# Optimization experiments

Measured on AMD Instinct MI355X. Metric: run time of the kernel, lower is better.

Reference implementation:

```python
"""One layer of a hybrid bidirectional encoder trunk (parallel head groups, Hymba-style),
applied with the same weights to two request groups.

Inputs:  x_prompt (BATCH, SEQ, D_MODEL), x_sample (DEC_BATCH, DEC_SEQ, D_MODEL),
         mem_prompt (BATCH, MEM_TOKENS, D_MODEL), mem_sample (DEC_BATCH, MEM_TOKENS, D_MODEL),
         plus layer weights stacked over DEPTH.
Outputs: (y_prompt (BATCH, SEQ, D_MODEL), y_sample (DEC_BATCH, DEC_SEQ, D_MODEL)).

Per layer:
  h = x + W_out [ NA(q_a,k_a,v_a) || DiffAttn(rope(q_b), rope(k_b), v_b) ],  [q_a..v_b] = RMSNorm(x) W_in
  h = h + MemCrossAttn(RMSNorm(h), RMSNorm(mem))
  h = h + SwiGLU(RMSNorm(h))
followed by one final RMSNorm.
"""
import math
import jax, jax.numpy as jnp
from jax import lax
import numpy as np

D_MODEL = 2048
BATCH = 2
SEQ = 16384
DEPTH = 1
DEC_BATCH = 4
DEC_SEQ = 4096

GRID_W = 64
NA_HEADS = 8
NA_HD = 128
NA_WIN_ROWS = 8
NA_WIN_COLS = 16
DIFF_HEADS = 8
DIFF_DK = 64
DIFF_DV = 2 * DIFF_DK
Q_BLOCK = 128
ROPE_THETA = 10000.0
MEM_TOKENS = 256
MEM_HEADS = 4
MEM_HD = D_MODEL // MEM_HEADS
D_FF = ((8 * D_MODEL // 3 + 255) // 256) * 256
NA_W = NA_HEADS * NA_HD
DIFF_QK_W = DIFF_HEADS * 2 * DIFF_DK
DIFF_V_W = DIFF_HEADS * DIFF_DV
MIX_W = NA_W + DIFF_V_W
IN_W = 3 * NA_W + 2 * DIFF_QK_W + DIFF_V_W
RMS_EPS = 1e-6
SUBLN_EPS = 1e-5


def rms_norm(x, g, eps=RMS_EPS):
    xf = x.astype(jnp.float32)
    y = xf * lax.rsqrt(jnp.mean(xf * xf, axis=-1, keepdims=True) + eps)
    return (y * g.astype(jnp.float32)).astype(x.dtype)


def rotary_tables(T):
    inv = 1.0 / (ROPE_THETA ** (jnp.arange(0, DIFF_DK, 2, dtype=jnp.float32) / DIFF_DK))
    ang = jnp.arange(T, dtype=jnp.float32)[:, None] * inv[None, :]
    ang = jnp.concatenate([ang, ang], axis=-1)
    return jnp.cos(ang), jnp.sin(ang)


def apply_rope(x, cos, sin):
    c = cos[None, :, None, None, :]
    s = sin[None, :, None, None, :]
    xf = x.astype(jnp.float32)
    x1, x2 = jnp.split(xf, 2, axis=-1)
    rot = jnp.concatenate([-x2, x1], axis=-1)
    return (xf * c + rot * s).astype(x.dtype)


def neighbourhood_attention(q, k, v, rpb):
    """2-D neighbourhood attention. q,k,v: (B, T, NA_HEADS, NA_HD); rpb: (NA_HEADS, 2*NA_WIN_ROWS-1, 2*NA_WIN_COLS-1)."""
    B, T = q.shape[0], q.shape[1]
    rows = T // GRID_W
    wr = min(NA_WIN_ROWS, rows)
    q4 = q.reshape(B, rows, GRID_W, NA_HEADS, NA_HD)
    k4 = k.reshape(B, rows, GRID_W, NA_HEADS, NA_HD)
    v4 = v.reshape(B, rows, GRID_W, NA_HEADS, NA_HD)
    col_start = np.clip(np.arange(GRID_W) - NA_WIN_COLS // 2, 0, GRID_W - NA_WIN_COLS)
    col_idx = col_start[:, None] + np.arange(NA_WIN_COLS)[None, :]
    dc_idx = col_idx - np.arange(GRID_W)[:, None] + (NA_WIN_COLS - 1)
    scale = NA_HD ** -0.5

    def row_block(r):
        rs = jnp.clip(r - wr // 2, 0, rows - wr)
        q_r = lax.dynamic_index_in_dim(q4, r, axis=1, keepdims=False)
        k_rows = lax.dynamic_slice_in_dim(k4, rs, wr, axis=1)
        v_rows = lax.dynamic_slice_in_dim(v4, rs, wr, axis=1)
        k_win = k_rows[:, :, col_idx]
        v_win = v_rows[:, :, col_idx]
        dr_idx = rs + jnp.arange(wr) - r + (NA_WIN_ROWS - 1)
        bias = rpb[:, dr_idx[None, :, None], dc_idx[:, None, :]]
        s = jnp.einsum('bchd,bicjhd->bhcij', q_r, k_win).astype(jnp.float32) * scale
        s = s + bias.astype(jnp.float32)[None]
        p = jax.nn.softmax(s.reshape(B, NA_HEADS, GRID_W, wr * NA_WIN_COLS), axis=-1)
        p = p.reshape(B, NA_HEADS, GRID_W, wr, NA_WIN_COLS).astype(v.dtype)
        return jnp.einsum('bhcij,bicjhd->bchd', p, v_win)

    out = lax.map(row_block, jnp.arange(rows, dtype=jnp.int32))
    return out.transpose(1, 0, 2, 3, 4).reshape(B, T, NA_W)


def differential_attention(q, k, v, lam, g_subln, lam_init):
    """q,k: (B, T, H, 2, DIFF_DK) (already rotated); v: (B, T, H, DIFF_DV)."""
    B, T = q.shape[0], q.shape[1]
    nblk = T // Q_BLOCK
    scale = DIFF_DK ** -0.5
    qb = q.reshape(B, nblk, Q_BLOCK, DIFF_HEADS, 2, DIFF_DK).transpose(1, 0, 2, 3, 4, 5)

    def q_block(qi):
        s = jnp.einsum('bqhsd,bkhsd->bhsqk', qi, k).astype(jnp.float32) * scale
        p = jax.nn.softmax(s, axis=-1)
        a = (p[:, :, 0] - lam * p[:, :, 1]).astype(v.dtype)
        return jnp.einsum('bhqk,bkhd->bqhd', a, v)

    o = lax.map(q_block, qb).transpose(1, 0, 2, 3, 4).reshape(B, T, DIFF_HEADS, DIFF_DV)
    o = rms_norm(o, g_subln, eps=SUBLN_EPS) * (1.0 - lam_init)
    return o.reshape(B, T, DIFF_V_W)


def memory_cross_attention(h, mem, g_x, g_mem, w_mq, w_mkv, w_mo):
    B, T = h.shape[0], h.shape[1]
    M = mem.shape[1]
    hn = rms_norm(h, g_x)
    mn = rms_norm(mem, g_mem)
    q = (hn @ w_mq).reshape(B, T, MEM_HEADS, MEM_HD)
    kv = mn @ w_mkv
    k = kv[..., :D_MODEL].reshape(B, M, MEM_HEADS, MEM_HD)
    v = kv[..., D_MODEL:].reshape(B, M, MEM_HEADS, MEM_HD)
    s = jnp.einsum('bqhd,bkhd->bhqk', q, k).astype(jnp.float32) * (MEM_HD ** -0.5)
    p = jax.nn.softmax(s, axis=-1).astype(v.dtype)
    o = jnp.einsum('bhqk,bkhd->bqhd', p, v).reshape(B, T, D_MODEL)
    return o @ w_mo


def swiglu_ffn(h, g_ffn, w_gate_up, w_down):
    hn = rms_norm(h, g_ffn)
    gu = hn @ w_gate_up
    gate, up = gu[..., :D_FF], gu[..., D_FF:]
    return (jax.nn.silu(gate) * up) @ w_down


def encoder_trunk(x, mem, g_mix, w_in, rpb, lam_q1, lam_k1, lam_q2, lam_k2, g_subln, w_out,
                  g_xattn, g_mem, w_mq, w_mkv, w_mo, g_ffn, w_gate_up, w_down, g_final):
    B, T = x.shape[0], x.shape[1]
    cos, sin = rotary_tables(T)
    splits = [NA_W, 2 * NA_W, 3 * NA_W, 3 * NA_W + DIFF_QK_W, 3 * NA_W + 2 * DIFF_QK_W]
    for l in range(DEPTH):
        lam_init = 0.8 - 0.6 * math.exp(-0.3 * l)
        xn = rms_norm(x, g_mix[l])
        proj = xn @ w_in[l]
        na_q, na_k, na_v, df_q, df_k, df_v = jnp.split(proj, splits, axis=-1)
        na_o = neighbourhood_attention(
            na_q.reshape(B, T, NA_HEADS, NA_HD),
            na_k.reshape(B, T, NA_HEADS, NA_HD),
            na_v.reshape(B, T, NA_HEADS, NA_HD), rpb[l])
        df_q = apply_rope(df_q.reshape(B, T, DIFF_HEADS, 2, DIFF_DK), cos, sin)
        df_k = apply_rope(df_k.reshape(B, T, DIFF_HEADS, 2, DIFF_DK), cos, sin)
        lam = (jnp.exp(jnp.sum(lam_q1[l].astype(jnp.float32) * lam_k1[l].astype(jnp.float32)))
               - jnp.exp(jnp.sum(lam_q2[l].astype(jnp.float32) * lam_k2[l].astype(jnp.float32)))
               + lam_init)
        df_o = differential_attention(df_q, df_k, df_v.reshape(B, T, DIFF_HEADS, DIFF_DV),
                                      lam, g_subln[l], lam_init)
        x = x + jnp.concatenate([na_o, df_o], axis=-1) @ w_out[l]
        x = x + memory_cross_attention(x, mem, g_xattn[l], g_mem[l], w_mq[l], w_mkv[l], w_mo[l])
        x = x + swiglu_ffn(x, g_ffn[l], w_gate_up[l], w_down[l])
    return rms_norm(x, g_final)


def setup_inputs(seed: int = 0) -> dict:
    key = jax.random.key(seed)
    ks = jax.random.split(key, 24)
    f32 = jnp.float32

    def w(k, shape, fan_in):
        return jax.random.normal(k, shape, f32) * (fan_in ** -0.5)

    def gain(k, shape):
        return 1.0 + 0.01 * jax.random.normal(k, shape, f32)

    return {
        "x_prompt": jax.random.normal(ks[0], (BATCH, SEQ, D_MODEL), f32),
        "x_sample": jax.random.normal(ks[1], (DEC_BATCH, DEC_SEQ, D_MODEL), f32),
        "mem_prompt": jax.random.normal(ks[2], (BATCH, MEM_TOKENS, D_MODEL), f32),
        "mem_sample": jax.random.normal(ks[3], (DEC_BATCH, MEM_TOKENS, D_MODEL), f32),
        "g_mix": gain(ks[4], (DEPTH, D_MODEL)),
        "w_in": w(ks[5], (DEPTH, D_MODEL, IN_W), D_MODEL),
        "rpb": 0.1 * jax.random.normal(ks[6], (DEPTH, NA_HEADS, 2 * NA_WIN_ROWS - 1, 2 * NA_WIN_COLS - 1), f32),
        "lam_q1": 0.1 * jax.random.normal(ks[7], (DEPTH, DIFF_DK), f32),
        "lam_k1": 0.1 * jax.random.normal(ks[8], (DEPTH, DIFF_DK), f32),
        "lam_q2": 0.1 * jax.random.normal(ks[9], (DEPTH, DIFF_DK), f32),
        "lam_k2": 0.1 * jax.random.normal(ks[10], (DEPTH, DIFF_DK), f32),
        "g_subln": gain(ks[11], (DEPTH, DIFF_DV)),
        "w_out": w(ks[12], (DEPTH, MIX_W, D_MODEL), MIX_W),
        "g_xattn": gain(ks[13], (DEPTH, D_MODEL)),
        "g_mem": gain(ks[14], (DEPTH, D_MODEL)),
        "w_mq": w(ks[15], (DEPTH, D_MODEL, D_MODEL), D_MODEL),
        "w_mkv": w(ks[16], (DEPTH, D_MODEL, 2 * D_MODEL), D_MODEL),
        "w_mo": w(ks[17], (DEPTH, D_MODEL, D_MODEL), D_MODEL),
        "g_ffn": gain(ks[18], (DEPTH, D_MODEL)),
        "w_gate_up": w(ks[19], (DEPTH, D_MODEL, 2 * D_FF), D_MODEL),
        "w_down": w(ks[20], (DEPTH, D_FF, D_MODEL), D_FF),
        "g_final": gain(ks[21], (D_MODEL,)),
    }


def reference(x_prompt, x_sample, mem_prompt, mem_sample, g_mix, w_in, rpb, lam_q1, lam_k1,
              lam_q2, lam_k2, g_subln, w_out, g_xattn, g_mem, w_mq, w_mkv, w_mo, g_ffn,
              w_gate_up, w_down, g_final):
    y_prompt = encoder_trunk(x_prompt, mem_prompt, g_mix, w_in, rpb, lam_q1, lam_k1, lam_q2, lam_k2,
                             g_subln, w_out, g_xattn, g_mem, w_mq, w_mkv, w_mo, g_ffn,
                             w_gate_up, w_down, g_final)
    y_sample = encoder_trunk(x_sample, mem_sample, g_mix, w_in, rpb, lam_q1, lam_k1, lam_q2, lam_k2,
                             g_subln, w_out, g_xattn, g_mem, w_mq, w_mkv, w_mo, g_ffn,
                             w_gate_up, w_down, g_final)
    return (y_prompt, y_sample)
```

## Files before the change

### kernel.hip

```cpp
#include <hip/hip_runtime.h>
#include <hip/hip_cooperative_groups.h>
#include <cstdio>
#include <cstdint>
namespace cg = cooperative_groups;

#ifndef MK_MULTI
#define MK_MULTI 0
#endif

#define LAS __attribute__((address_space(3)))
typedef unsigned short bf16_t;
typedef short bf16x8 __attribute__((ext_vector_type(8)));
typedef short s16x4 __attribute__((ext_vector_type(4)));
typedef float f32x2 __attribute__((ext_vector_type(2)));
typedef float f32x4 __attribute__((ext_vector_type(4)));
typedef float f32x16 __attribute__((ext_vector_type(16)));
typedef unsigned u32x2 __attribute__((ext_vector_type(2)));
typedef unsigned u32x4 __attribute__((ext_vector_type(4)));

constexpr int DM = 2048, TP = 16384, TS = 4096, NP = 2 * TP, NS = 4 * TS, MT = NP + NS;
constexpr int INW = 6144, DFF = 5632, NGU = 2 * DFF, MEMT = 256, NMEM = 6 * MEMT, NSW = 1024;
constexpr float RMS_EPS = 1e-6f, SUBLN_EPS = 1e-5f, LOG2E = 1.4426950408889634f;
constexpr float NA_QS = 0.08838834764831845f * LOG2E, DF_QS = 0.125f * LOG2E, MEM_QS = 0.04419417382415922f * LOG2E;
constexpr float LAM_INIT = 0.2f;

constexpr size_t MiB = 1u << 20;
constexpr size_t WS_SS = 0, WS_RS0 = 6 * MiB, WS_ROPE = 7 * MiB, WS_WIN = 11 * MiB, WS_WOUT = 35 * MiB, WS_WMQ = 43 * MiB, WS_WMO = 51 * MiB,
                 WS_WMKV = 59 * MiB, WS_WGU = 75 * MiB, WS_WDN = 119 * MiB, WS_MN = 141 * MiB, WS_KB = 147 * MiB, WS_VB = 153 * MiB,
                 WS_WQK = 159 * MiB, WS_WVO = 183 * MiB, WS_O1 = 207 * MiB, WS_XB = 239 * MiB, WS_BIG = 431 * MiB, WS_END = 1007 * MiB;
constexpr size_t WS_BAR = 6 * MiB + 512 * 1024;
constexpr size_t WS_H1B = WS_BIG, WS_S = WS_BIG + 192 * MiB, WS_P = WS_BIG + 384 * MiB, WS_ACT = WS_BIG;

constexpr int LDS_BYTES = 147456, NTHREADS = 512;

__device__ __forceinline__ unsigned cvt_pk_bf16(float lo, float hi) { unsigned r; asm volatile("v_cvt_pk_bf16_f32 %0, %1, %2" : "=v"(r) : "v"(lo), "v"(hi)); return r; }
__device__ __forceinline__ unsigned f2bf(float f) { unsigned u = __builtin_bit_cast(unsigned, f); return (u + 0x7fffu + ((u >> 16) & 1u)) >> 16; }
__device__ __forceinline__ unsigned pk2(float lo, float hi) { return f2bf(lo) | (f2bf(hi) << 16); }
__device__ __forceinline__ float wave_sum(float v) {
#pragma unroll
    for (int o = 1; o < 64; o <<= 1) v += __shfl_xor(v, o);
    return v;
}
__device__ __forceinline__ float wave_max(float v) {
#pragma unroll
    for (int o = 1; o < 64; o <<= 1) v = fmaxf(v, __shfl_xor(v, o));
    return v;
}
__device__ __forceinline__ int tid_l(int widk) { int t; asm volatile("v_mbcnt_lo_u32_b32 %0, -1, 0\n\tv_mbcnt_hi_u32_b32 %0, -1, %0\n\tv_or_b32 %0, %1, %0" : "=&v"(t) : "s"(widk << 6)); return t; }
__device__ __forceinline__ void grid_barrier(unsigned* ctr, unsigned target, int tid) {
    asm volatile("s_waitcnt vmcnt(0) lgkmcnt(0)" ::: "memory");
    __syncthreads();
    if (tid == 0) {
        __builtin_amdgcn_fence(__ATOMIC_RELEASE, "agent");
        asm volatile("s_waitcnt vmcnt(0)" ::: "memory");
        (void)__hip_atomic_fetch_add(ctr, 1u, __ATOMIC_RELAXED, __HIP_MEMORY_SCOPE_AGENT);
        unsigned spins = 0;
        while (__hip_atomic_load(ctr, __ATOMIC_RELAXED, __HIP_MEMORY_SCOPE_AGENT) < target && ++spins < (1u << 22)) __builtin_amdgcn_s_sleep(2);
        __builtin_amdgcn_fence(__ATOMIC_ACQUIRE, "agent");
        asm volatile("s_waitcnt vmcnt(0)" ::: "memory");
    }
    __syncthreads();
}
__device__ __forceinline__ int batch_of_pm(int pm) { return pm < 128 ? (pm >> 6) : 2 + ((pm - 128) >> 4); }

namespace pg8 {
constexpr int BM = 256, BK = 64, HALF = 128, HTB = HALF * BK * 2, STAGE_BYTES = 8 * HTB, NXCD = 8, WGM = 8;
__host__ __device__ __forceinline__ int lds_byte(int r, int c) { const int st = (r >> 4) * 2 + (c >> 5), rr = r & 15, cc = c & 31, ob = rr * 64 + cc * 2; return st * 1024 + (ob ^ (((ob >> 9) & 1) << 5)); }
__host__ __device__ __forceinline__ void stage_rc(int b, int& R, int& C) { const int st = b / 1024, sb = b % 1024, swz = sb ^ (((sb >> 9) & 1) << 5); R = (st >> 1) * 16 + swz / 64; C = (st & 1) * 32 + (swz % 64) / 2; }
__host__ __device__ __forceinline__ int perm32(int rho) { const int n = rho >> 4, i = rho & 15; return 8 * (i >> 2) + 4 * n + (i & 3); }

struct Unit { int pm, pn, z; };

__device__ __forceinline__ void tile_decode(int wgid, int nM, int nN, int& pm, int& pn) {
    const int nwg = nM * nN;
    { const int q = nwg / NXCD, r = nwg % NXCD, xcd = wgid % NXCD, off = wgid / NXCD; wgid = (xcd < r ? xcd * (q + 1) : r * (q + 1) + (xcd - r) * q) + off; }
    const int nig = WGM * nN, gid = wgid / nig, fm = gid * WGM, gsz = (nM - fm) < WGM ? (nM - fm) : WGM;
    pm = fm + ((wgid % nig) % gsz); pn = (wgid % nig) / gsz;
}
struct Sched {
    const char *A0, *B0, *A1, *B1; int nM0, nN0, n0, nM1, n1; size_t tA, tB, bstride; int G, c;
    __device__ __forceinline__ bool next(int i, Unit& u) const {
        int L = i * G + c;
        if (L < n0) { tile_decode(L, nM0, nN0, u.pm, u.pn); u.z = 0; return true; }
        L -= n0; if (L < n1) { u.pm = L % nM1; u.pn = L / nM1; u.z = 1; return true; }
        return false;
    }
    __device__ __forceinline__ const char* abase(const Unit& u) const { return (u.z ? A1 : A0) + (size_t)u.pm * tA; }
    __device__ __forceinline__ const char* bbase(const Unit& u) const { return (u.z ? B1 : B0) + (size_t)u.pn * tB + (bstride ? (size_t)batch_of_pm(u.pm) * bstride : (size_t)0); }
};
struct PreSched {
    const char *Kb, *Vb, *Wmq, *Wmo; int G, c;
    __device__ __forceinline__ bool next(int i, Unit& u) const { const int L = i * G + c; if (L >= 384) return false; u.z = L / 8; const int t = L & 7; if (u.z < 24) { u.pm = 0; u.pn = t; } else { u.pm = t; u.pn = 0; } return true; }
    __device__ __forceinline__ const char* abase(const Unit& u) const { const int zz = u.z % 24, b = zz >> 2, h = zz & 3;
        return u.z < 24 ? Kb + ((size_t)(b * 256) * DM + h * 512) * 2 : Wmo + ((size_t)(u.pm * 256) * DM + h * 512) * 2; }
    __device__ __forceinline__ const char* bbase(const Unit& u) const { const int zz = u.z % 24, b = zz >> 2, h = zz & 3;
        return u.z < 24 ? Wmq + ((size_t)(u.pn * 256) * DM + h * 512) * 2 : Vb + ((size_t)(b * 256) * DM + h * 512) * 2; }
};

template <class Epi, class SchedT, bool ALIGN_EPI, bool SP2>
__device__ __forceinline__ void gemm_phase(LAS unsigned char* lds, const int widk, const int K, const int ld, const SchedT& S, const Epi& E) {
    const int tid = tid_l(widk), wid = __builtin_amdgcn_readfirstlane(tid >> 6), lane = tid & 63, wr = wid >> 2, wc = wid & 3, fr = lane & 15, fq = lane >> 4;
    const int nt = K / BK;
    unsigned voffA[2], voffB[2];
#pragma unroll
    for (int i = 0; i < 2; ++i) { int R, C; stage_rc(tid * 16 + i * 8192, R, C); const int Rb = Epi::PERM ? ((R & ~31) + perm32(R & 31)) : R;
        voffA[i] = (unsigned)(R * ld + C) * 2u; voffB[i] = (unsigned)(Rb * ld + C) * 2u; }
    const size_t kstep = (size_t)(BK * 2);
    const size_t hstep = (size_t)HALF * ld * 2;
    const unsigned ldsw = (unsigned)wid * 1024u;
    const int aoff = lds_byte(wr * 64 + fr, fq * 8), boff = lds_byte(wc * 32 + fr, fq * 8);
#define PG8_SA(b, h) (((b) * 2 + (h)) * HTB)
#define PG8_SB(b, h) ((4 + (b) * 2 + (h)) * HTB)
#define PG8_STAGE(bufoff, gbase, voff) do { _Pragma("unroll") for (int _i = 0; _i < 2; ++_i) \
        __builtin_amdgcn_global_load_lds((const unsigned*)((const char*)(gbase) + (voff)[_i]), (LAS unsigned*)(lds + (bufoff) + ldsw + _i * 8192), 16, 0, 0); } while (0)
#define PG8_LDA(dst, b, h) do { _Pragma("unroll") for (int m = 0; m < 4; ++m) _Pragma("unroll") for (int k = 0; k < 2; ++k) dst[m][k] = *(const LAS bf16x8*)(lds + PG8_SA(b, h) + aoff + m * 2048 + k * 1024); } while (0)
#define PG8_LDB(dst, b, h) do { _Pragma("unroll") for (int n = 0; n < 2; ++n) _Pragma("unroll") for (int k = 0; k < 2; ++k) dst[n][k] = *(const LAS bf16x8*)(lds + PG8_SB(b, h) + boff + n * 2048 + k * 1024); } while (0)
#define PG8_MMA(ai, bj, At, Bt) do { __builtin_amdgcn_s_setprio(1); _Pragma("unroll") for (int m = 0; m < 4; ++m) _Pragma("unroll") for (int n = 0; n < 2; ++n) _Pragma("unroll") for (int k = 0; k < 2; ++k) \
        acc[ai][bj][m][n] = __builtin_amdgcn_mfma_f32_16x16x32_bf16(Bt[n][k], At[m][k], acc[ai][bj][m][n], 0, 0, 0); __builtin_amdgcn_s_setprio(0); } while (0)
#define PG8_WAIT_V(n) asm volatile("s_waitcnt vmcnt(" #n ")" ::: "memory")
#define PG8_WAIT_L(n) asm volatile("s_waitcnt lgkmcnt(" #n ")" ::: "memory")
#define PG8_BAR __builtin_amdgcn_s_barrier()
#define PG8_SCHED __builtin_amdgcn_sched_barrier(0)
    Unit cur, nxt; int ui = 0;
    if (!S.next(0, cur)) return;
    f32x4 acc[2][2][4][2];
#pragma unroll
    for (int a = 0; a < 2; ++a)
#pragma unroll
        for (int b = 0; b < 2; ++b)
#pragma unroll
            for (int m = 0; m < 4; ++m)
#pragma unroll
                for (int n = 0; n < 2; ++n) acc[a][b][m][n] = (f32x4){0.f, 0.f, 0.f, 0.f};
    bf16x8 At[4][2], B0[2][2], B1[2][2];
    const char* cA = S.abase(cur); const char* cB = S.bbase(cur);
    if constexpr (SP2) {
        PG8_STAGE(PG8_SB(0, 0), cB, voffB); PG8_STAGE(PG8_SB(0, 1), cB + hstep, voffB); PG8_STAGE(PG8_SA(0, 0), cA, voffA); PG8_STAGE(PG8_SA(0, 1), cA + hstep, voffA);
        if (wr == 1) PG8_BAR;
        PG8_WAIT_V(2); PG8_BAR;
        PG8_STAGE(PG8_SB(1, 0), cB + kstep, voffB); PG8_STAGE(PG8_SA(1, 0), cA + kstep, voffA); PG8_STAGE(PG8_SB(1, 1), cB + hstep + kstep, voffB);
        PG8_WAIT_V(6); PG8_BAR;
    } else {
        PG8_STAGE(PG8_SB(0, 0), cB, voffB); PG8_STAGE(PG8_SA(0, 0), cA, voffA); PG8_STAGE(PG8_SB(0, 1), cB + hstep, voffB); PG8_STAGE(PG8_SA(0, 1), cA + hstep, voffA);
        if (wr == 1) PG8_BAR;
        PG8_WAIT_V(4); PG8_BAR;
        PG8_STAGE(PG8_SB(1, 0), cB + kstep, voffB); PG8_STAGE(PG8_SA(1, 0), cA + kstep, voffA); PG8_STAGE(PG8_SB(1, 1), cB + hstep + kstep, voffB);
        PG8_WAIT_V(6); PG8_BAR;
    }
    for (;;) {
// ... 85 lines not shown
                    for (int bj = 0; bj < 2; ++bj) { const f32x4 v0 = acc[ai][bj][m][0], v1 = acc[ai][bj][m][1]; u32x4 w;
                        w.x = cvt_pk_bf16(v0[0], v0[1]); w.y = cvt_pk_bf16(v0[2], v0[3]); w.z = cvt_pk_bf16(v1[0], v1[1]); w.w = cvt_pk_bf16(v1[2], v1[3]);
                        *(u32x4*)(rowp + bj * HALF) = w; } }
            return;
        }
        const int pn = u.pn; const bool rp = (pn >= 12 && pn < 20);
        const float sc = pn < 4 ? NA_QS : ((pn >= 12 && pn < 16) ? DF_QS : 1.0f);
        if (!rp) {
            bf16_t* base = proj + pn * BM + wc * 32 + 8 * fq;
#pragma unroll
            for (int ai = 0; ai < 2; ++ai)
#pragma unroll
                for (int m = 0; m < 4; ++m) { const int row = row0 + ai * HALF + m * 16; const float rr = rs0[row] * sc; bf16_t* rowp = base + (size_t)row * INW;
#pragma unroll
                    for (int bj = 0; bj < 2; ++bj) { const f32x4 v0 = acc[ai][bj][m][0] * rr, v1 = acc[ai][bj][m][1] * rr; u32x4 w;
                        w.x = cvt_pk_bf16(v0[0], v0[1]); w.y = cvt_pk_bf16(v0[2], v0[3]); w.z = cvt_pk_bf16(v1[0], v1[1]); w.w = cvt_pk_bf16(v1[2], v1[3]);
                        *(u32x4*)(rowp + bj * HALF) = w; } }
        } else {
            const int dd0 = 16 * (wc & 1) + 4 * fq;
            bf16_t* base = proj + pn * BM + (wc >> 1) * 64 + dd0;
#pragma unroll
            for (int ai = 0; ai < 2; ++ai)
#pragma unroll
                for (int m = 0; m < 4; ++m) { const int row = row0 + ai * HALF + m * 16; const float rr = rs0[row] * sc; bf16_t* rowp = base + (size_t)row * INW;
                    const int t = row < NP ? (row & (TP - 1)) : (row & (TS - 1));
                    const f32x4 cs0 = *(const f32x4*)(rope + (size_t)t * 32 + dd0), cs1 = *(const f32x4*)(rope + (size_t)t * 32 + dd0 + 2);
#pragma unroll
                    for (int bj = 0; bj < 2; ++bj) { const f32x4 x1 = acc[ai][bj][m][0] * rr, x2 = acc[ai][bj][m][1] * rr;
                        const float a0 = x1[0] * cs0[0] - x2[0] * cs0[1], a1 = x1[1] * cs0[2] - x2[1] * cs0[3], a2 = x1[2] * cs1[0] - x2[2] * cs1[1], a3 = x1[3] * cs1[2] - x2[3] * cs1[3];
                        const float b0 = x2[0] * cs0[0] + x1[0] * cs0[1], b1 = x2[1] * cs0[2] + x1[1] * cs0[3], b2 = x2[2] * cs1[0] + x1[2] * cs1[1], b3 = x2[3] * cs1[2] + x1[3] * cs1[3];
                        u32x2 wa, wb; wa.x = cvt_pk_bf16(a0, a1); wa.y = cvt_pk_bf16(a2, a3); wb.x = cvt_pk_bf16(b0, b1); wb.y = cvt_pk_bf16(b2, b3);
                        *(u32x2*)(rowp + bj * HALF) = wa; *(u32x2*)(rowp + bj * HALF + 32) = wb; } }
        }
    }
};
struct EpiPre {
    static constexpr bool PERM = true;
    bf16_t* wqk; bf16_t* wvo;
    __device__ __forceinline__ void operator()(AccRef acc, const Unit& u, int wr, int wc, int fr, int fq) const {
        const int zz = u.z % 24, b = zz >> 2, h = zz & 3; bf16_t* base; int ldc; float sc;
        if (u.z < 24) { base = wqk + ((size_t)(b * 1024 + h * 256)) * DM + u.pn * BM; ldc = DM; sc = MEM_QS; }
        else { base = wvo + ((size_t)(b * 2048 + u.pm * BM)) * NSW + h * 256; ldc = NSW; sc = 1.0f; }
        base += wc * 32 + 8 * fq;
#pragma unroll
        for (int ai = 0; ai < 2; ++ai)
#pragma unroll
            for (int m = 0; m < 4; ++m) { bf16_t* rowp = base + (size_t)(wr * 64 + fr + ai * HALF + m * 16) * ldc;
#pragma unroll
                for (int bj = 0; bj < 2; ++bj) { const f32x4 v0 = acc[ai][bj][m][0] * sc, v1 = acc[ai][bj][m][1] * sc; u32x4 w;
                    w.x = cvt_pk_bf16(v0[0], v0[1]); w.y = cvt_pk_bf16(v0[2], v0[3]); w.z = cvt_pk_bf16(v1[0], v1[1]); w.w = cvt_pk_bf16(v1[2], v1[3]);
                    *(u32x4*)(rowp + bj * HALF) = w; } }
    }
};
__device__ __forceinline__ float row_rs4(const float* ss, int row, int fq) {
    const f32x4* p = (const f32x4*)(ss + (size_t)row * 32 + fq * 8); const f32x4 a = p[0], b = p[1];
    float s = ((a[0] + a[1]) + (a[2] + a[3])) + ((b[0] + b[1]) + (b[2] + b[3]));
    s += __shfl_xor(s, 16); s += __shfl_xor(s, 32);
    return __builtin_amdgcn_rsqf(s * (1.0f / DM) + RMS_EPS);
}
struct EpiResid {
    static constexpr bool PERM = false;
    const float* basef; const bf16_t* baseb; bf16_t* ob; int ldo; float* ss;
    __device__ __forceinline__ void operator()(AccRef acc, const Unit& u, int wr, int wc, int fr, int fq) const {
        const int col0 = u.pn * BM + wc * 32 + 4 * fq;
#pragma unroll
        for (int ai = 0; ai < 2; ++ai)
#pragma unroll
            for (int m = 0; m < 4; ++m) { const int row = u.pm * BM + ai * HALF + wr * 64 + m * 16 + fr; const size_t off = (size_t)row * DM + col0; bf16_t* orow = ob + (size_t)row * ldo + col0; float q = 0.f;
#pragma unroll
                for (int bj = 0; bj < 2; ++bj)
#pragma unroll
                    for (int n = 0; n < 2; ++n) { const int o2 = bj * HALF + n * 16; f32x4 bv;
                        if (baseb) { const u32x2 w = *(const u32x2*)(baseb + off + o2); bv = (f32x4){__uint_as_float(w.x << 16), __uint_as_float(w.x & 0xffff0000u), __uint_as_float(w.y << 16), __uint_as_float(w.y & 0xffff0000u)}; }
                        else bv = *(const f32x4*)(basef + off + o2);
                        const f32x4 o = bv + acc[ai][bj][m][n]; q += (o[0] * o[0] + o[1] * o[1]) + (o[2] * o[2] + o[3] * o[3]);
                        u32x2 w2; w2.x = cvt_pk_bf16(o[0], o[1]); w2.y = cvt_pk_bf16(o[2], o[3]); *(u32x2*)(orow + o2) = w2; }
                q += __shfl_xor(q, 16); q += __shfl_xor(q, 32);
                if (fq == 0) ss[(size_t)row * 32 + u.pn * 4 + wc] = q; }
    }
};
struct EpiX { static constexpr bool PERM = false; const float* xp; const float* xs; bf16_t* ob; float* ss;
    __device__ __forceinline__ void operator()(AccRef acc, const Unit& u, int wr, int wc, int fr, int fq) const {
        const float* base = (u.pm < NP / 256) ? xp : xs - (size_t)NP * DM; EpiResid E{base, nullptr, ob, DM, ss}; E(acc, u, wr, wc, fr, fq); } };
struct EpiS {
    static constexpr bool PERM = false;
    float* S; const float* ss;
    __device__ __forceinline__ void operator()(AccRef acc, const Unit& u, int wr, int wc, int fr, int fq) const {
        const int col0 = u.pn * BM + wc * 32 + 4 * fq;
#pragma unroll
        for (int ai = 0; ai < 2; ++ai)
#pragma unroll
            for (int m = 0; m < 4; ++m) { const int row = u.pm * BM + ai * HALF + wr * 64 + m * 16 + fr; const float rr = row_rs4(ss, row, fq); float* rowp = S + (size_t)row * NSW + col0;
#pragma unroll
                for (int bj = 0; bj < 2; ++bj)
#pragma unroll
                    for (int n = 0; n < 2; ++n) *(f32x4*)(rowp + bj * HALF + n * 16) = acc[ai][bj][m][n] * rr; }
    }
};
struct EpiGU {
    static constexpr bool PERM = true;
    bf16_t* act; const float* ss;
    __device__ __forceinline__ void operator()(AccRef acc, const Unit& u, int wr, int wc, int fr, int fq) const {
        bf16_t* base = act + u.pn * HALF + wc * 32 + 8 * fq;
#pragma unroll
        for (int ai = 0; ai < 2; ++ai)
#pragma unroll
            for (int m = 0; m < 4; ++m) { const int row = u.pm * BM + ai * HALF + wr * 64 + m * 16 + fr; const float rr = row_rs4(ss, row, fq); float o[8];
#pragma unroll
                for (int n = 0; n < 2; ++n)
#pragma unroll
                    for (int e = 0; e < 4; ++e) { const float g = acc[ai][0][m][n][e] * rr, up = acc[ai][1][m][n][e] * rr;
                        o[n * 4 + e] = g * __builtin_amdgcn_rcpf(1.0f + __builtin_amdgcn_exp2f(-g * LOG2E)) * up; }
                u32x4 w; w.x = cvt_pk_bf16(o[0], o[1]); w.y = cvt_pk_bf16(o[2], o[3]); w.z = cvt_pk_bf16(o[4], o[5]); w.w = cvt_pk_bf16(o[6], o[7]);
                *(u32x4*)(base + (size_t)row * DFF) = w; }
    }
};
}

namespace att {
#define SBAR() __builtin_amdgcn_sched_barrier(0)
constexpr float THR = 8.0f;
constexpr int SHM_V = 16384, SHM_K = 16384, OFF_K = 2 * SHM_V, OFF_WS = OFF_K + 2 * SHM_K, OFF_RPB = OFF_WS + 8 * 256, OFF_STG = OFF_RPB + 2048, OFF_END = OFF_STG + 8 * 8192;
constexpr int DF_R = 5, DF_D = 4;
constexpr int DF_K = DF_R * SHM_V, DF_KSZ = 8192, DF_WS = DF_K + DF_R * DF_KSZ, DF_STG = 0  , DF_END = DF_WS + 8 * 256;
static_assert(8 * 8192 <= DF_K, "output stage fits inside the V ring");
static_assert(DF_END <= 147456 && OFF_END <= 147456, "attention LDS maps fit the dynamic LDS allocation");
__device__ __forceinline__ int crow(int r, int hi) { return (r & 3) + 8 * (r >> 2) + 4 * hi; }
#define KSWZ128(row, colB) ((row) * 256 + ((colB) ^ (((row) & 7) << 4)))
#define KSWZ64(row, colB) ((row) * 128 + ((colB) ^ ((((row) >> 1) & 7) << 4)))
__device__ __forceinline__ int v_st(int k, int c) { const int kk = (k & ~0xC) | ((k & 4) << 1) | ((k & 8) >> 1); return ((kk >> 3) * 4 + (c >> 5)) * 512 + ((kk & 7) * 32 + (c & 31)) * 2; }
__device__ __forceinline__ int v_rd_base(int lane) { return ((lane & 3) << 3) | (((lane >> 2) & 3) << 6) | (((lane >> 4) & 1) << 5) | (((lane >> 5) & 1) << 8); }
constexpr int v_rd_off(int d0, int ks, int half) { return d0 * 512 + ks * 4096 + half * 2048; }
template <int OFF> __device__ __forceinline__ s16x4 tr_read(int vb) { s16x4 r; asm volatile("ds_read_b64_tr_b16 %0, %1 offset:%2" : "=&v"(r) : "v"(vb), "i"(OFF) : "memory"); return r; }
template <int D0> __device__ __forceinline__ void pv_one(f32x16& od, int vb, bf16x8 pa0, bf16x8 pa1, bf16x8 pa2, bf16x8 pa3) {
    const s16x4 l0 = tr_read<v_rd_off(D0, 0, 0)>(vb), h0 = tr_read<v_rd_off(D0, 0, 1)>(vb), l1 = tr_read<v_rd_off(D0, 1, 0)>(vb), h1 = tr_read<v_rd_off(D0, 1, 1)>(vb);
    const s16x4 l2 = tr_read<v_rd_off(D0, 2, 0)>(vb), h2 = tr_read<v_rd_off(D0, 2, 1)>(vb), l3 = tr_read<v_rd_off(D0, 3, 0)>(vb), h3 = tr_read<v_rd_off(D0, 3, 1)>(vb);
    asm volatile("s_waitcnt lgkmcnt(0)" ::: "memory"); SBAR();
#define PK(L, H) (bf16x8){L[0], L[1], L[2], L[3], H[0], H[1], H[2], H[3]}
    od = __builtin_amdgcn_mfma_f32_32x32x16_bf16(pa0, PK(l0, h0), od, 0, 0, 0);
    od = __builtin_amdgcn_mfma_f32_32x32x16_bf16(pa1, PK(l1, h1), od, 0, 0, 0);
    od = __builtin_amdgcn_mfma_f32_32x32x16_bf16(pa2, PK(l2, h2), od, 0, 0, 0);
    od = __builtin_amdgcn_mfma_f32_32x32x16_bf16(pa3, PK(l3, h3), od, 0, 0, 0);
#undef PK
}
template <int D0> __device__ __forceinline__ void pv_rd(s16x4 (&L)[4], s16x4 (&H)[4], int vb) {
    L[0] = tr_read<v_rd_off(D0, 0, 0)>(vb); H[0] = tr_read<v_rd_off(D0, 0, 1)>(vb); L[1] = tr_read<v_rd_off(D0, 1, 0)>(vb); H[1] = tr_read<v_rd_off(D0, 1, 1)>(vb);
    L[2] = tr_read<v_rd_off(D0, 2, 0)>(vb); H[2] = tr_read<v_rd_off(D0, 2, 1)>(vb); L[3] = tr_read<v_rd_off(D0, 3, 0)>(vb); H[3] = tr_read<v_rd_off(D0, 3, 1)>(vb);
}
#define PV_PK(L, H) (bf16x8){L[0], L[1], L[2], L[3], H[0], H[1], H[2], H[3]}
#define PV_MMA(od, L, H) do { od = __builtin_amdgcn_mfma_f32_32x32x16_bf16(pa0, PV_PK(L[0], H[0]), od, 0, 0, 0); od = __builtin_amdgcn_mfma_f32_32x32x16_bf16(pa1, PV_PK(L[1], H[1]), od, 0, 0, 0); \
    od = __builtin_amdgcn_mfma_f32_32x32x16_bf16(pa2, PV_PK(L[2], H[2]), od, 0, 0, 0); od = __builtin_amdgcn_mfma_f32_32x32x16_bf16(pa3, PV_PK(L[3], H[3]), od, 0, 0, 0); } while (0)
__device__ __forceinline__ void pv_all_pre(f32x16* o, int vb, bf16x8 pa0, bf16x8 pa1, bf16x8 pa2, bf16x8 pa3) {
    s16x4 L0[4], H0[4], L1[4], H1[4], L2[4], H2[4], L3[4], H3[4];
    pv_rd<0>(L0, H0, vb); pv_rd<1>(L1, H1, vb);
    asm volatile("s_waitcnt lgkmcnt(8)" ::: "memory"); SBAR(); PV_MMA(o[0], L0, H0); SBAR();
    pv_rd<2>(L2, H2, vb);
    asm volatile("s_waitcnt lgkmcnt(8)" ::: "memory"); SBAR(); PV_MMA(o[1], L1, H1); SBAR();
    pv_rd<3>(L3, H3, vb);
    asm volatile("s_waitcnt lgkmcnt(8)" ::: "memory"); SBAR(); PV_MMA(o[2], L2, H2); SBAR();
    asm volatile("s_waitcnt lgkmcnt(0)" ::: "memory"); SBAR(); PV_MMA(o[3], L3, H3); SBAR();
}
__device__ __forceinline__ void pv_all(f32x16* o, int vb, bf16x8 pa0, bf16x8 pa1, bf16x8 pa2, bf16x8 pa3) {
    pv_one<0>(o[0], vb, pa0, pa1, pa2, pa3); pv_one<1>(o[1], vb, pa0, pa1, pa2, pa3); pv_one<2>(o[2], vb, pa0, pa1, pa2, pa3); pv_one<3>(o[3], vb, pa0, pa1, pa2, pa3);
}
__device__ __forceinline__ void softmax_tile(f32x16& p0, f32x16& p1, float& m_reg, float& l_reg, float& alpha, bf16x8& pa0, bf16x8& pa1, bf16x8& pa2, bf16x8& pa3) {
    float pmax = p0[0];
#pragma unroll
    for (int r = 1; r < 16; ++r) pmax = fmaxf(pmax, p0[r]);
#pragma unroll
    for (int r = 0; r < 16; ++r) pmax = fmaxf(pmax, p1[r]);
    { auto rr = __builtin_amdgcn_permlane32_swap(__float_as_uint(pmax), __float_as_uint(pmax), false, false); pmax = fmaxf(__uint_as_float(rr[0]), __uint_as_float(rr[1])); }
    float mn;
    if (__builtin_expect(__all(pmax - m_reg <= THR), 1)) { mn = m_reg; alpha = 1.f; }
    else { mn = fmaxf(m_reg, pmax); alpha = __builtin_amdgcn_exp2f(m_reg - mn); m_reg = mn; }
#pragma unroll
    for (int r = 0; r < 16; ++r) { p0[r] = __builtin_amdgcn_exp2f(p0[r] - mn); p1[r] = __builtin_amdgcn_exp2f(p1[r] - mn); }
    float ps = 0.f;
#pragma unroll
    for (int r = 0; r < 16; ++r) ps += p0[r];
// ... 242 lines not shown
        u32x4 o; o.x = pk2(s[0 * 33], s[1 * 33]); o.y = pk2(s[2 * 33], s[3 * 33]); o.z = pk2(s[4 * 33], s[5 * 33]); o.w = pk2(s[6 * 33], s[7 * 33]);
        *(u32x4*)(WT + (size_t)dest_row<MODE>(n0 + n) * K + k0 + 8 * c) = o; }
    asm volatile("s_waitcnt lgkmcnt(0)" ::: "memory");
}
__device__ __forceinline__ float row_ssq(const float* xrow, int lane, f32x4 (&v)[8]) {
    const f32x4* xr = (const f32x4*)xrow + lane; float s = 0.f;
#pragma unroll
    for (int j = 0; j < 8; ++j) { v[j] = xr[64 * j]; s += (v[j][0] * v[j][0] + v[j][1] * v[j][1]) + (v[j][2] * v[j][2] + v[j][3] * v[j][3]); }
    return wave_sum(s);
}
__device__ __forceinline__ void sincos_d(double x, double& sn, double& cs) {
    const double k = __builtin_rint(x * 0.6366197723675814); const double r0 = __builtin_fma(-k, 1.5707963267948966, x); const double r = __builtin_fma(-k, 6.123233995736766e-17, r0);
    const double r2 = r * r;
    double s = -1.0 / 1307674368000.0; s = s * r2 + 1.0 / 6227020800.0; s = s * r2 - 1.0 / 39916800.0; s = s * r2 + 1.0 / 362880.0; s = s * r2 - 1.0 / 5040.0; s = s * r2 + 1.0 / 120.0; s = s * r2 - 1.0 / 6.0; s = s * r2 * r + r;
    double c = 1.0 / 20922789888000.0; c = c * r2 - 1.0 / 87178291200.0; c = c * r2 + 1.0 / 479001600.0; c = c * r2 - 1.0 / 3628800.0; c = c * r2 + 1.0 / 40320.0; c = c * r2 - 1.0 / 720.0; c = c * r2 + 1.0 / 24.0; c = c * r2 - 0.5; c = c * r2 + 1.0;
    const int q = ((int)k) & 3;
    sn = (q == 0) ? s : (q == 1) ? c : (q == 2) ? -s : -c;
    cs = (q == 0) ? c : (q == 1) ? -s : (q == 2) ? -c : s;
}

struct Args { const float* in[22]; float* out; unsigned char* ws; int ph_lo, ph_hi; };
constexpr int NPHASE = 10;

__global__ void __launch_bounds__(NTHREADS, 2) fwd_kernel(Args a) {
    extern __shared__ __attribute__((aligned(16))) unsigned char lds[];
    LAS unsigned char* ldsl = (LAS unsigned char*)lds;
    const int widk = __builtin_amdgcn_readfirstlane((int)(threadIdx.x >> 6));
    const int G = gridDim.x, bx = blockIdx.x, vcu = (G % 8 == 0) ? (bx % 8) * (G / 8) + bx / 8 : bx;
#define x_p (ap->in[0])
#define x_s (ap->in[1])
#define mem_p (ap->in[2])
#define mem_s (ap->in[3])
#define g_mix (ap->in[4])
#define w_in (ap->in[5])
#define rpb (ap->in[6])
#define lam_q1 (ap->in[7])
#define lam_k1 (ap->in[8])
#define lam_q2 (ap->in[9])
#define lam_k2 (ap->in[10])
#define g_subln (ap->in[11])
#define w_out (ap->in[12])
#define g_xattn (ap->in[13])
#define g_mem (ap->in[14])
#define w_mq (ap->in[15])
#define w_mkv (ap->in[16])
#define w_mo (ap->in[17])
#define g_ffn (ap->in[18])
#define w_gu (ap->in[19])
#define w_dn (ap->in[20])
#define g_final (ap->in[21])
#define out (ap->out)
#define WSP() const __attribute__((address_space(4))) Args* ap = (const __attribute__((address_space(4))) Args*)__builtin_amdgcn_kernarg_segment_ptr(); asm volatile("" : "+s"(ap)); unsigned char* ws = ap->ws
#define SS ((float*)(ws + WS_SS))
#define RS0 ((float*)(ws + WS_RS0))
#define ROPE ((f32x2*)(ws + WS_ROPE))
#define WIN ((bf16_t*)(ws + WS_WIN))
#define WOUT ((bf16_t*)(ws + WS_WOUT))
#define WMQ ((bf16_t*)(ws + WS_WMQ))
#define WMO ((bf16_t*)(ws + WS_WMO))
#define WMKV ((bf16_t*)(ws + WS_WMKV))
#define WGU ((bf16_t*)(ws + WS_WGU))
#define WDN ((bf16_t*)(ws + WS_WDN))
#define MN ((bf16_t*)(ws + WS_MN))
#define KB ((bf16_t*)(ws + WS_KB))
#define VB ((bf16_t*)(ws + WS_VB))
#define WQK ((bf16_t*)(ws + WS_WQK))
#define WVO ((bf16_t*)(ws + WS_WVO))
#define O1S ((float*)(ws + WS_O1))
#define XB ((bf16_t*)(ws + WS_XB))
#define PROJ ((bf16_t*)(ws + WS_BIG))
#define H1B ((bf16_t*)(ws + WS_H1B))
#define SB ((float*)(ws + WS_S))
#define PB ((bf16_t*)(ws + WS_P))
#define ACT ((bf16_t*)(ws + WS_ACT))
#define MIX XB
#define H2B XB
    const int lo = a.ph_lo, hi_ph = a.ph_hi;
    if (lo < 0) cg::this_grid().sync();
#ifdef ONLY_PHASE
#define IN(k) ((k) == ONLY_PHASE && lo <= (k) && (k) < hi_ph)
#else
#define IN(k) (lo <= (k) && (k) < hi_ph)
#endif
#define SEAM(k) do { if (IN(k) && IN((k) + 1)) { WSP(); grid_barrier((unsigned*)(ws + WS_BAR), (unsigned)((k) + 1 - lo) * (unsigned)G, tid_l(widk)); } } while (0)
    const int NGW = G * 8;
#define TIDS() const int tid = tid_l(widk), lane = tid & 63, wave = __builtin_amdgcn_readfirstlane(tid >> 6), gw = vcu * 8 + wave; (void)lane; (void)gw

    if (IN(0)) { WSP(); TIDS();
        LAS float* scr = (LAS float*)(ldsl + wave * 16384);
        constexpr int I0 = (DM / 64) * (INW / 32), I1 = (DM / 64) * (DM / 32), I2 = I1, I3 = (DM / 64) * (4096 / 32), I4 = (DM / 64) * (NGU / 32), I5 = (DFF / 64) * (DM / 32);
        constexpr int NIT = I0 + I1 + I2 + I3 + I4 + I5;
        for (int it = gw; it < NIT; it += NGW) {
            int r = it;
            if (r < I0) { p0_transpose_item<1>(w_in, DM, INW, WIN, g_mix, scr, r, lane); continue; } r -= I0;
            if (r < I1) { p0_transpose_item<0>(w_out, DM, DM, WOUT, nullptr, scr, r, lane); continue; } r -= I1;
            if (r < I2) { p0_transpose_item<0>(w_mo, DM, DM, WMO, nullptr, scr, r, lane); continue; } r -= I2;
            if (r < I3) { p0_transpose_item<0>(w_mkv, DM, 4096, WMKV, nullptr, scr, r, lane); continue; } r -= I3;
            if (r < I4) { p0_transpose_item<2>(w_gu, DM, NGU, WGU, g_ffn, scr, r, lane); continue; } r -= I4;
            p0_transpose_item<0>(w_dn, DFF, DM, WDN, nullptr, scr, r, lane);
        }
        for (int k = gw; k < DM; k += NGW) { const float g = g_xattn[k]; const f32x4* src = (const f32x4*)(w_mq + (size_t)k * DM) + lane; u32x2* dst = (u32x2*)(WMQ + (size_t)k * DM) + lane;
#pragma unroll
            for (int j = 0; j < 8; ++j) { const f32x4 v = src[64 * j] * g; u32x2 w; w.x = pk2(v[0], v[1]); w.y = pk2(v[2], v[3]); dst[64 * j] = w; } }
        for (int m = gw; m < MT; m += NGW) { const float* xr = m < NP ? x_p + (size_t)m * DM : x_s + (size_t)(m - NP) * DM; f32x4 v[8];
            const float s = row_ssq(xr, lane, v); if (lane == 0) RS0[m] = 1.0f / sqrtf(s * (1.0f / DM) + RMS_EPS);
            u32x2* dst = (u32x2*)(XB + (size_t)m * DM) + lane;
#pragma unroll
            for (int j = 0; j < 8; ++j) { u32x2 w; w.x = pk2(v[j][0], v[j][1]); w.y = pk2(v[j][2], v[j][3]); dst[64 * j] = w; } }
        for (int m = gw; m < NMEM; m += NGW) { const float* xr = m < 512 ? mem_p + (size_t)m * DM : mem_s + (size_t)(m - 512) * DM; f32x4 v[8];
            const float s = row_ssq(xr, lane, v); const float rr = 1.0f / sqrtf(s * (1.0f / DM) + RMS_EPS);
            u32x2* dst = (u32x2*)(MN + (size_t)m * DM) + lane; const f32x4* gp = (const f32x4*)g_mem + lane;
#pragma unroll
            for (int j = 0; j < 8; ++j) { const f32x4 g = gp[64 * j]; u32x2 w; w.x = pk2(v[j][0] * rr * g[0], v[j][1] * rr * g[1]); w.y = pk2(v[j][2] * rr * g[2], v[j][3] * rr * g[3]); dst[64 * j] = w; } }
        for (int e = vcu * NTHREADS + tid; e < TP * 32; e += G * NTHREADS) { const int t = e >> 5, dd = e & 31;
            double pw = 1.0; for (int i = 0; i < dd; ++i) pw *= 1.333521432163324;
            const float inv = 1.0f / (float)pw; const float ang = (float)t * inv; double sn, cs; sincos_d((double)ang, sn, cs);
            ROPE[e] = (f32x2){(float)cs, (float)sn}; }
    }
    SEAM(0);

    if (IN(1)) { WSP();
        pg8::Sched S{(const char*)XB, (const char*)WIN, (const char*)MN, (const char*)WMKV, MT / 256, INW / 256, (MT / 256) * (INW / 256), NMEM / 256, (NMEM / 256) * 16,
                     (size_t)256 * DM * 2, (size_t)256 * DM * 2, 0, G, bx};
        pg8::EpiInProj E{PROJ, KB, VB, RS0, ROPE};
        pg8::gemm_phase<pg8::EpiInProj, pg8::Sched, true, true>(ldsl, widk, DM, DM, S, E);
    }
    SEAM(1);

    if (IN(2)) { WSP(); TIDS();
#if !defined(P2_PART) || P2_PART == 1
        { pg8::PreSched S{(const char*)KB, (const char*)VB, (const char*)WMQ, (const char*)WMO, G, bx}; pg8::EpiPre E{WQK, WVO};
          pg8::gemm_phase<pg8::EpiPre, pg8::PreSched, true, true>(ldsl, widk, 512, DM, S, E); }
#endif
        __syncthreads();
#if !defined(P2_PART) || P2_PART == 2
        for (int id = vcu; id < 1024 + 512; id += G) {
            const bool pr = id < 1024; const int i2 = pr ? id : id - 1024;
            const int rg = pr ? (i2 & 63) : (i2 & 15), h = pr ? ((i2 >> 6) & 7) : ((i2 >> 4) & 7), b = pr ? (i2 >> 9) : (i2 >> 7);
            att::na_unit(PROJ, MIX, rpb, pr ? b * TP : NP + b * TS, pr ? TP / 64 : TS / 64, h, rg, (char*)lds, widk);
        }
#endif
#if !defined(P2_PART) || P2_PART == 3
        float lam;
        { const float a1 = wave_sum(lam_q1[lane] * lam_k1[lane]), a2 = wave_sum(lam_q2[lane] * lam_k2[lane]); lam = __expf(a1) - __expf(a2) + LAM_INIT; lam = __builtin_bit_cast(float, __builtin_amdgcn_readfirstlane(__builtin_bit_cast(int, lam))); }
        float* o1s = O1S + (size_t)bx * 64 * NTHREADS;
#ifndef DIFF_REPS
#define DIFF_REPS 1
#endif
        for (int rep = 0; rep < DIFF_REPS; ++rep)
        for (int id = vcu; id < 1024 + 512; id += G) {
            const bool pr = id < 1024; const int i2 = pr ? id : id - 1024;
            const int qb = pr ? (i2 & 63) : (i2 & 15), bh = pr ? (i2 >> 6) : (i2 >> 4);
            att::diff_unit(PROJ, MIX, o1s, g_subln, lam, pr ? (bh >> 3) * TP : NP + (bh >> 3) * TS, pr ? TP : TS, bh & 7, qb, (char*)lds, widk);
        }
#endif
    }
    SEAM(2);

    if (IN(3)) { WSP();
        pg8::Sched S{(const char*)MIX, (const char*)WOUT, nullptr, nullptr, MT / 256, DM / 256, (MT / 256) * (DM / 256), 1, 0, (size_t)256 * DM * 2, (size_t)256 * DM * 2, 0, G, bx};
        pg8::EpiX E{x_p, x_s, H1B, SS};
        pg8::gemm_phase<pg8::EpiX, pg8::Sched, true, true>(ldsl, widk, DM, DM, S, E);
    }
    SEAM(3);

    if (IN(4)) { WSP();
        pg8::Sched S{(const char*)H1B, (const char*)WQK, nullptr, nullptr, MT / 256, NSW / 256, (MT / 256) * (NSW / 256), 1, 0, (size_t)256 * DM * 2, (size_t)256 * DM * 2, (size_t)NSW * DM * 2, G, bx};
        pg8::EpiS E{SB, SS};
        pg8::gemm_phase<pg8::EpiS, pg8::Sched, true, true>(ldsl, widk, DM, DM, S, E);
    }
    SEAM(4);

    if (IN(5)) { WSP(); TIDS();
        for (int m = gw; m < MT; m += NGW) {
            const f32x4* sp = (const f32x4*)(SB + (size_t)m * NSW) + lane; u32x2* pp = (u32x2*)(PB + (size_t)m * NSW) + lane;
#pragma unroll
            for (int hh = 0; hh < 4; ++hh) { f32x4 v = sp[64 * hh]; const float mx = wave_max(fmaxf(fmaxf(v[0], v[1]), fmaxf(v[2], v[3])));
                v[0] = __builtin_amdgcn_exp2f(v[0] - mx); v[1] = __builtin_amdgcn_exp2f(v[1] - mx); v[2] = __builtin_amdgcn_exp2f(v[2] - mx); v[3] = __builtin_amdgcn_exp2f(v[3] - mx);
                const float rl = 1.0f / wave_sum((v[0] + v[1]) + (v[2] + v[3]));
                u32x2 w; w.x = pk2(v[0] * rl, v[1] * rl); w.y = pk2(v[2] * rl, v[3] * rl); pp[64 * hh] = w; }
        }
    }
    SEAM(5);

    if (IN(6)) { WSP();
        pg8::Sched S{(const char*)PB, (const char*)WVO, nullptr, nullptr, MT / 256, DM / 256, (MT / 256) * (DM / 256), 1, 0, (size_t)256 * NSW * 2, (size_t)256 * NSW * 2, (size_t)DM * NSW * 2, G, bx};
        pg8::EpiResid E{nullptr, H1B, H2B, DM, SS};
        pg8::gemm_phase<pg8::EpiResid, pg8::Sched, true, true>(ldsl, widk, NSW, NSW, S, E);
    }
    SEAM(6);

    if (IN(7)) { WSP();
        pg8::Sched S{(const char*)H2B, (const char*)WGU, nullptr, nullptr, MT / 256, NGU / 256, (MT / 256) * (NGU / 256), 1, 0, (size_t)256 * DM * 2, (size_t)256 * DM * 2, 0, G, bx};
        pg8::EpiGU E{ACT, SS};
        pg8::gemm_phase<pg8::EpiGU, pg8::Sched, true, true>(ldsl, widk, DM, DM, S, E);
    }
    SEAM(7);

    if (IN(8)) { WSP();
        pg8::Sched S{(const char*)ACT, (const char*)WDN, nullptr, nullptr, MT / 256, DM / 256, (MT / 256) * (DM / 256), 1, 0, (size_t)256 * DFF * 2, (size_t)256 * DFF * 2, 0, G, bx};
        pg8::EpiResid E{nullptr, H2B, (bf16_t*)out + DM, 2 * DM, SS};
        pg8::gemm_phase<pg8::EpiResid, pg8::Sched, true, true>(ldsl, widk, DFF, DFF, S, E);
    }
    SEAM(8);

    if (IN(9)) { WSP(); TIDS();
        for (int m = gw; m < MT; m += NGW) {
            float sq = lane < 32 ? SS[(size_t)m * 32 + lane] : 0.f; sq = wave_sum(sq); const float rr = __builtin_amdgcn_rsqf(sq * (1.0f / DM) + RMS_EPS);
            const u32x2* hp = (const u32x2*)((const bf16_t*)out + (size_t)m * (2 * DM) + DM) + lane;
            u32x2 hv[8];
#pragma unroll
            for (int j = 0; j < 8; ++j) hv[j] = hp[64 * j];
            asm volatile("s_waitcnt vmcnt(0)" ::: "memory");
            f32x4* op = (f32x4*)(out + (size_t)m * DM) + lane; const f32x4* gp = (const f32x4*)g_final + lane;
#pragma unroll
            for (int j = 0; j < 8; ++j) { const f32x4 g = gp[64 * j];
                const f32x4 v = (f32x4){__uint_as_float(hv[j].x << 16), __uint_as_float(hv[j].x & 0xffff0000u), __uint_as_float(hv[j].y << 16), __uint_as_float(hv[j].y & 0xffff0000u)};
                op[64 * j] = v * rr * g; }
        }
    }
#undef IN
#undef SEAM
#undef TIDS
}
#undef x_p
#undef x_s
#undef mem_p
#undef mem_s
#undef g_mix
#undef w_in
#undef rpb
#undef lam_q1
#undef lam_k1
#undef lam_q2
#undef lam_k2
#undef g_subln
#undef w_out
#undef g_xattn
#undef g_mem
#undef w_mq
#undef w_mkv
#undef w_mo
#undef g_ffn
#undef w_gu
#undef w_dn
#undef g_final
#undef out
#undef WSP
#undef SS
#undef RS0
#undef ROPE
#undef WIN
#undef WOUT
#undef WMQ
#undef WMO
#undef WMKV
#undef WGU
#undef WDN
#undef MN
#undef KB
#undef VB
#undef WQK
#undef WVO
#undef O1S
#undef XB
#undef PROJ
// ... 34 lines not shown
```

Before: 9.771 ms.

## Fuse memory cross-attention softmax into score GEMM epilogue, drop separate phase

```diff
diff --git a/kernel.hip b/kernel.hip
--- a/kernel.hip
+++ b/kernel.hip
@@ -64,7 +64,7 @@
 __device__ __forceinline__ int batch_of_pm(int pm) { return pm < 128 ? (pm >> 6) : 2 + ((pm - 128) >> 4); }
 
 namespace pg8 {
-constexpr int BM = 256, BK = 64, HALF = 128, HTB = HALF * BK * 2, STAGE_BYTES = 8 * HTB, NXCD = 8, WGM = 8;
+constexpr int BM = 256, BK = 64, HALF = 128, HTB = HALF * BK * 2, STAGE_BYTES = 8 * HTB, NXCD = 8, WGM = 4;
 __host__ __device__ __forceinline__ int lds_byte(int r, int c) { const int st = (r >> 4) * 2 + (c >> 5), rr = r & 15, cc = c & 31, ob = rr * 64 + cc * 2; return st * 1024 + (ob ^ (((ob >> 9) & 1) << 5)); }
 __host__ __device__ __forceinline__ void stage_rc(int b, int& R, int& C) { const int st = b / 1024, sb = b % 1024, swz = sb ^ (((sb >> 9) & 1) << 5); R = (st >> 1) * 16 + swz / 64; C = (st & 1) * 32 + (swz % 64) / 2; }
 __host__ __device__ __forceinline__ int perm32(int rho) { const int n = rho >> 4, i = rho & 15; return 8 * (i >> 2) + 4 * n + (i & 3); }
@@ -316,19 +316,47 @@
 struct EpiX { static constexpr bool PERM = false; const float* xp; const float* xs; bf16_t* ob; float* ss;
     __device__ __forceinline__ void operator()(AccRef acc, const Unit& u, int wr, int wc, int fr, int fq) const {
         const float* base = (u.pm < NP / 256) ? xp : xs - (size_t)NP * DM; EpiResid E{base, nullptr, ob, DM, ss}; E(acc, u, wr, wc, fr, fq); } };
-struct EpiS {
+struct EpiSm {
     static constexpr bool PERM = false;
-    float* S; const float* ss;
+    bf16_t* P; const float* ss; LAS unsigned char* tab;
     __device__ __forceinline__ void operator()(AccRef acc, const Unit& u, int wr, int wc, int fr, int fq) const {
+        float rr[2][4];
+#pragma unroll
+        for (int ai = 0; ai < 2; ++ai)
+#pragma unroll
+            for (int m = 0; m < 4; ++m) { const int rl = ai * HALF + wr * 64 + m * 16 + fr; const float r_ = row_rs4(ss, u.pm * BM + rl, fq); rr[ai][m] = r_;
+                float mx = acc[ai][0][m][0][0];
+#pragma unroll
+                for (int bj = 0; bj < 2; ++bj)
+#pragma unroll
+                    for (int n = 0; n < 2; ++n) { const f32x4 v = acc[ai][bj][m][n]; mx = fmaxf(fmaxf(mx, fmaxf(v[0], v[1])), fmaxf(v[2], v[3])); }
+                mx *= r_; mx = fmaxf(mx, __shfl_xor(mx, 16)); mx = fmaxf(mx, __shfl_xor(mx, 32));
+                float sm = 0.f;
+#pragma unroll
+                for (int bj = 0; bj < 2; ++bj)
+#pragma unroll
+                    for (int n = 0; n < 2; ++n) { const f32x4 v = acc[ai][bj][m][n];
+                        sm += (__builtin_amdgcn_exp2f(v[0] * r_ - mx) + __builtin_amdgcn_exp2f(v[1] * r_ - mx)) + (__builtin_amdgcn_exp2f(v[2] * r_ - mx) + __builtin_amdgcn_exp2f(v[3] * r_ - mx)); }
+                sm += __shfl_xor(sm, 16); sm += __shfl_xor(sm, 32);
+                if (fq == 0) *(LAS f32x2*)(tab + (rl * 4 + wc) * 8) = (f32x2){mx, sm}; }
+        asm volatile("s_waitcnt lgkmcnt(0)" ::: "memory"); __builtin_amdgcn_s_barrier(); asm volatile("" ::: "memory");
         const int col0 = u.pn * BM + wc * 32 + 4 * fq;
 #pragma unroll
         for (int ai = 0; ai < 2; ++ai)
 #pragma unroll
-            for (int m = 0; m < 4; ++m) { const int row = u.pm * BM + ai * HALF + wr * 64 + m * 16 + fr; const float rr = row_rs4(ss, row, fq); float* rowp = S + (size_t)row * NSW + col0;
+            for (int m = 0; m < 4; ++m) { const int rl = ai * HALF + wr * 64 + m * 16 + fr; const float r_ = rr[ai][m];
+                const f32x4 t0 = *(const LAS f32x4*)(tab + rl * 32), t1 = *(const LAS f32x4*)(tab + rl * 32 + 16);
+                const float M = fmaxf(fmaxf(t0[0], t0[2]), fmaxf(t1[0], t1[2]));
+                const float L = (t0[1] * __builtin_amdgcn_exp2f(t0[0] - M) + t0[3] * __builtin_amdgcn_exp2f(t0[2] - M)) + (t1[1] * __builtin_amdgcn_exp2f(t1[0] - M) + t1[3] * __builtin_amdgcn_exp2f(t1[2] - M));
+                const float inv = __builtin_amdgcn_rcpf(L);
+                bf16_t* rowp = P + (size_t)(u.pm * BM + rl) * NSW + col0;
 #pragma unroll
                 for (int bj = 0; bj < 2; ++bj)
 #pragma unroll
-                    for (int n = 0; n < 2; ++n) *(f32x4*)(rowp + bj * HALF + n * 16) = acc[ai][bj][m][n] * rr; }
+                    for (int n = 0; n < 2; ++n) { const f32x4 v = acc[ai][bj][m][n]; u32x2 w;
+                        w.x = cvt_pk_bf16(__builtin_amdgcn_exp2f(v[0] * r_ - M) * inv, __builtin_amdgcn_exp2f(v[1] * r_ - M) * inv);
+                        w.y = cvt_pk_bf16(__builtin_amdgcn_exp2f(v[2] * r_ - M) * inv, __builtin_amdgcn_exp2f(v[3] * r_ - M) * inv);
+                        *(u32x2*)(rowp + bj * HALF + n * 16) = w; } }
     }
 };
 struct EpiGU {
@@ -737,7 +765,8 @@
 #else
 #define IN(k) (lo <= (k) && (k) < hi_ph)
 #endif
-#define SEAM(k) do { if (IN(k) && IN((k) + 1)) { WSP(); grid_barrier((unsigned*)(ws + WS_BAR), (unsigned)((k) + 1 - lo) * (unsigned)G, tid_l(widk)); } } while (0)
+    int nbar = 0;
+#define SEAM(k) do { if (IN(k) && IN((k) + 1)) { WSP(); ++nbar; grid_barrier((unsigned*)(ws + WS_BAR), (unsigned)nbar * (unsigned)G, tid_l(widk)); } } while (0)
     const int NGW = G * 8;
 #define TIDS() const int tid = tid_l(widk), lane = tid & 63, wave = __builtin_amdgcn_readfirstlane(tid >> 6), gw = vcu * 8 + wave; (void)lane; (void)gw
 
@@ -821,22 +850,11 @@
 
     if (IN(4)) { WSP();
         pg8::Sched S{(const char*)H1B, (const char*)WQK, nullptr, nullptr, MT / 256, NSW / 256, (MT / 256) * (NSW / 256), 1, 0, (size_t)256 * DM * 2, (size_t)256 * DM * 2, (size_t)NSW * DM * 2, G, bx};
-        pg8::EpiS E{SB, SS};
-        pg8::gemm_phase<pg8::EpiS, pg8::Sched, true, true>(ldsl, widk, DM, DM, S, E);
+        pg8::EpiSm E{PB, SS, ldsl + pg8::STAGE_BYTES};
+        pg8::gemm_phase<pg8::EpiSm, pg8::Sched, true, true>(ldsl, widk, DM, DM, S, E);
     }
     SEAM(4);
 
-    if (IN(5)) { WSP(); TIDS();
-        for (int m = gw; m < MT; m += NGW) {
-            const f32x4* sp = (const f32x4*)(SB + (size_t)m * NSW) + lane; u32x2* pp = (u32x2*)(PB + (size_t)m * NSW) + lane;
-#pragma unroll
-            for (int hh = 0; hh < 4; ++hh) { f32x4 v = sp[64 * hh]; const float mx = wave_max(fmaxf(fmaxf(v[0], v[1]), fmaxf(v[2], v[3])));
-                v[0] = __builtin_amdgcn_exp2f(v[0] - mx); v[1] = __builtin_amdgcn_exp2f(v[1] - mx); v[2] = __builtin_amdgcn_exp2f(v[2] - mx); v[3] = __builtin_amdgcn_exp2f(v[3] - mx);
-                const float rl = 1.0f / wave_sum((v[0] + v[1]) + (v[2] + v[3]));
-                u32x2 w; w.x = pk2(v[0] * rl, v[1] * rl); w.y = pk2(v[2] * rl, v[3] * rl); pp[64 * hh] = w; }
-        }
-    }
-    SEAM(5);
 
     if (IN(6)) { WSP();
         pg8::Sched S{(const char*)PB, (const char*)WVO, nullptr, nullptr, MT / 256, DM / 256, (MT / 256) * (DM / 256), 1, 0, (size_t)256 * NSW * 2, (size_t)256 * NSW * 2, (size_t)DM * NSW * 2, G, bx};
```

Result: no change. 9.677 ms (-1.0%).
